# Kernel optimization log

Hardware: AMD Instinct MI355X
Metric: run time of the kernel (lower is better)

The kernel has to match this reference:

```python
"""Hybrid bidirectional encoder layer (parallel head groups, Hymba-style), applied to two request groups with the same weights.

Inputs:
  x_prompt (BATCH, SEQ, D_MODEL), x_sample (DEC_BATCH, DEC_SEQ, D_MODEL)
  c_prompt (BATCH, D_MODEL), c_sample (DEC_BATCH, D_MODEL)  per-sequence conditioning vectors
  per-layer weights stacked on a leading DEPTH axis.
Outputs: (y_prompt (BATCH, SEQ, D_MODEL), y_sample (DEC_BATCH, DEC_SEQ, D_MODEL)).

Per layer:
  adaLN: silu(c) @ w_ada + b_ada -> shift/scale/gate for the mixer and FFN sub-layers.
  mixer sub-layer: sandwich RMSNorm; one combined input projection whose columns are split into
    [pool channels | q low-rank latent | kv low-rank latent | shared rotary key];
    head group A: centred multi-scale mean pooling (windows 2,4,8,16) minus token, per-group linear, per-channel scale;
    head group B: bidirectional multi-head latent attention with decoupled rotary key;
    per-group output RMSNorm, concat, one output projection, post RMSNorm, gated residual add.
  FFN sub-layer: sandwich RMSNorm, adaLN modulation, SwiGLU, post RMSNorm, gated residual add.
"""
import jax, jax.numpy as jnp
from jax import lax

D_MODEL = 1024
BATCH = 8
SEQ = 8192
DEPTH = 1
DEC_BATCH = 1
DEC_SEQ = 16384

POOL_WIDTH = 256
POOL_WINDOWS = (2, 4, 8, 16)
N_POOL_GROUPS = 4
POOL_GROUP_DIM = POOL_WIDTH // N_POOL_GROUPS
N_HEADS = 6
QK_NOPE_DIM = 128
QK_ROPE_DIM = 64
QK_HEAD_DIM = QK_NOPE_DIM + QK_ROPE_DIM
V_HEAD_DIM = 128
ATTN_WIDTH = N_HEADS * V_HEAD_DIM
MIX_WIDTH = POOL_WIDTH + ATTN_WIDTH
Q_LORA_RANK = 384
KV_LORA_RANK = 256
IN_WIDTH = POOL_WIDTH + Q_LORA_RANK + KV_LORA_RANK + QK_ROPE_DIM
D_FF = -(-8 * D_MODEL // (3 * 256)) * 256
Q_BLOCK = 128
ROPE_THETA = 10000.0
EPS = 1e-6
N_MOD = 6


def rms_norm(x, g):
    xf = x.astype(jnp.float32)
    y = xf * lax.rsqrt(jnp.mean(xf * xf, axis=-1, keepdims=True) + EPS)
    return (y * g.astype(jnp.float32)).astype(x.dtype)


def rope_tables(S):
    inv_freq = ROPE_THETA ** (-jnp.arange(0, QK_ROPE_DIM, 2, dtype=jnp.float32) / QK_ROPE_DIM)
    ang = jnp.arange(S, dtype=jnp.float32)[:, None] * inv_freq[None, :]
    return jnp.cos(ang), jnp.sin(ang)


def apply_rope(x, cos, sin):
    half = QK_ROPE_DIM // 2
    x1, x2 = x[..., :half], x[..., half:]
    cos = cos.astype(x.dtype)
    sin = sin.astype(x.dtype)
    return jnp.concatenate([x1 * cos - x2 * sin, x2 * cos + x1 * sin], axis=-1)


def multiscale_pool(u, pool_w, pool_scale):
    B, S, _ = u.shape
    ug = u.astype(jnp.float32).reshape(B, S, N_POOL_GROUPS, POOL_GROUP_DIM)
    cs = jnp.concatenate([jnp.zeros((B, 1, N_POOL_GROUPS, POOL_GROUP_DIM), jnp.float32),
                          jnp.cumsum(ug, axis=1)], axis=1)
    t = jnp.arange(S)[:, None]
    w = jnp.array(POOL_WINDOWS, dtype=jnp.int32)[None, :]
    lo = jnp.clip(t - w // 2, 0, S)
    hi = jnp.clip(t + w - w // 2, 0, S)
    gidx = jnp.arange(N_POOL_GROUPS)[None, :]
    win_sum = cs[:, hi, gidx] - cs[:, lo, gidx]
    count = (hi - lo).astype(jnp.float32)[None, :, :, None]
    pooled = win_sum / count - ug
    mixed = jnp.einsum('bsgc,gcd->bsgd', pooled.astype(u.dtype), pool_w)
    return mixed.reshape(B, S, POOL_WIDTH) * pool_scale


def mla_attention(cq, ckv, k_pe, g_q_a, w_uq, g_kv_a, w_ukv):
    B, S, _ = cq.shape
    cos, sin = rope_tables(S)
    q = (rms_norm(cq, g_q_a) @ w_uq).reshape(B, S, N_HEADS, QK_HEAD_DIM)
    kv = (rms_norm(ckv, g_kv_a) @ w_ukv).reshape(B, S, N_HEADS, QK_NOPE_DIM + V_HEAD_DIM)
    scale = QK_HEAD_DIM ** -0.5
    q_nope = q[..., :QK_NOPE_DIM] * scale
    q_pe = apply_rope(q[..., QK_NOPE_DIM:], cos[:, None, :], sin[:, None, :]) * scale
    k_nope = kv[..., :QK_NOPE_DIM]
    v = kv[..., QK_NOPE_DIM:]
    k_rot = apply_rope(k_pe, cos, sin)
    nb = S // Q_BLOCK
    qn_b = q_nope.reshape(B, nb, Q_BLOCK, N_HEADS, QK_NOPE_DIM).transpose(1, 0, 2, 3, 4)
    qr_b = q_pe.reshape(B, nb, Q_BLOCK, N_HEADS, QK_ROPE_DIM).transpose(1, 0, 2, 3, 4)

    def block(args):
        qn, qr = args
        s = (jnp.einsum('bqhd,bkhd->bhqk', qn, k_nope)
             + jnp.einsum('bqhr,bkr->bhqk', qr, k_rot)).astype(jnp.float32)
        p = jax.nn.softmax(s, axis=-1).astype(v.dtype)
        return jnp.einsum('bhqk,bkhd->bqhd', p, v)

    o = lax.map(block, (qn_b, qr_b))
    return o.transpose(1, 0, 2, 3, 4).reshape(B, S, ATTN_WIDTH)


def encoder_layer(x, c, w_ada, b_ada, g_mix_pre, g_mix_post, w_in, pool_w, pool_scale,
                  g_q_a, w_uq, g_kv_a, w_ukv, g_pool_out, g_attn_out, w_out,
                  g_ffn_pre, g_ffn_post, w_gate, w_up, w_down):
    B, S, D = x.shape
    mod = (jax.nn.silu(c) @ w_ada + b_ada).reshape(B, N_MOD, 1, D)
    shift1, scale1, gate1 = mod[:, 0], mod[:, 1], mod[:, 2]
    shift2, scale2, gate2 = mod[:, 3], mod[:, 4], mod[:, 5]

    h = rms_norm(x, g_mix_pre) * (1 + scale1) + shift1
    z = h @ w_in
    u, cq, ckv, k_pe = jnp.split(
        z, [POOL_WIDTH, POOL_WIDTH + Q_LORA_RANK, POOL_WIDTH + Q_LORA_RANK + KV_LORA_RANK], axis=-1)
    pool_out = multiscale_pool(u, pool_w, pool_scale)
    attn_out = mla_attention(cq, ckv, k_pe, g_q_a, w_uq, g_kv_a, w_ukv)
    merged = jnp.concatenate([rms_norm(pool_out, g_pool_out),
                              rms_norm(attn_out, g_attn_out)], axis=-1) @ w_out
    x = x + gate1 * rms_norm(merged, g_mix_post)

    h = rms_norm(x, g_ffn_pre) * (1 + scale2) + shift2
    f = (jax.nn.silu(h @ w_gate) * (h @ w_up)) @ w_down
    return x + gate2 * rms_norm(f, g_ffn_post)


def setup_inputs(seed: int = 0) -> dict:
    key = jax.random.key(seed)
    ks = jax.random.split(key, 32)
    f32 = jnp.float32
    L = DEPTH

    def nrm(k, shape, scale):
        return jax.random.normal(k, shape, f32) * scale

    def gain(k, n):
        return 1.0 + 0.05 * jax.random.normal(k, (L, n), f32)

    return {
        'x_prompt': nrm(ks[0], (BATCH, SEQ, D_MODEL), 1.0),
        'x_sample': nrm(ks[1], (DEC_BATCH, DEC_SEQ, D_MODEL), 1.0),
        'c_prompt': nrm(ks[2], (BATCH, D_MODEL), 1.0),
        'c_sample': nrm(ks[3], (DEC_BATCH, D_MODEL), 1.0),
        'w_ada': nrm(ks[4], (L, D_MODEL, N_MOD * D_MODEL), D_MODEL ** -0.5),
        'b_ada': nrm(ks[5], (L, N_MOD * D_MODEL), 0.1),
        'g_mix_pre': gain(ks[6], D_MODEL),
        'g_mix_post': gain(ks[7], D_MODEL),
        'w_in': nrm(ks[8], (L, D_MODEL, IN_WIDTH), D_MODEL ** -0.5),
        'pool_w': nrm(ks[9], (L, N_POOL_GROUPS, POOL_GROUP_DIM, POOL_GROUP_DIM), POOL_GROUP_DIM ** -0.5),
        'pool_scale': gain(ks[10], POOL_WIDTH),
        'g_q_a': gain(ks[11], Q_LORA_RANK),
        'w_uq': nrm(ks[12], (L, Q_LORA_RANK, N_HEADS * QK_HEAD_DIM), Q_LORA_RANK ** -0.5),
        'g_kv_a': gain(ks[13], KV_LORA_RANK),
        'w_ukv': nrm(ks[14], (L, KV_LORA_RANK, N_HEADS * (QK_NOPE_DIM + V_HEAD_DIM)), KV_LORA_RANK ** -0.5),
        'g_pool_out': gain(ks[15], POOL_WIDTH),
        'g_attn_out': gain(ks[16], ATTN_WIDTH),
        'w_out': nrm(ks[17], (L, MIX_WIDTH, D_MODEL), MIX_WIDTH ** -0.5),
        'g_ffn_pre': gain(ks[18], D_MODEL),
        'g_ffn_post': gain(ks[19], D_MODEL),
        'w_gate': nrm(ks[20], (L, D_MODEL, D_FF), D_MODEL ** -0.5),
        'w_up': nrm(ks[21], (L, D_MODEL, D_FF), D_MODEL ** -0.5),
        'w_down': nrm(ks[22], (L, D_FF, D_MODEL), D_FF ** -0.5),
    }


def reference(x_prompt, x_sample, c_prompt, c_sample, w_ada, b_ada, g_mix_pre, g_mix_post,
              w_in, pool_w, pool_scale, g_q_a, w_uq, g_kv_a, w_ukv, g_pool_out, g_attn_out,
              w_out, g_ffn_pre, g_ffn_post, w_gate, w_up, w_down):
    def run(x, c):
        for l in range(DEPTH):
            x = encoder_layer(x, c, w_ada[l], b_ada[l], g_mix_pre[l], g_mix_post[l], w_in[l],
                              pool_w[l], pool_scale[l], g_q_a[l], w_uq[l], g_kv_a[l], w_ukv[l],
                              g_pool_out[l], g_attn_out[l], w_out[l], g_ffn_pre[l], g_ffn_post[l],
                              w_gate[l], w_up[l], w_down[l])
        return x

    y_prompt = run(x_prompt, c_prompt)
    y_sample = run(x_sample, c_sample)
    return (y_prompt, y_sample)
```

## Files before the change

kernel.hip:

```cpp
#include <hip/hip_runtime.h>
#include <hip/hip_cooperative_groups.h>
#include <cstdio>
#include <cstdint>
namespace cg = cooperative_groups;

#ifndef MK_PER_PHASE
#define MK_PER_PHASE 0
#endif

constexpr int DM = 1024, T_P = 65536, T_S = 16384, TT = T_P + T_S, SEQ_P = 8192, SEQ_S = 16384, NBATCH = 9;
constexpr int NH = 6, DQK = 192, DNOPE = 128, DROPE = 64, DV = 128, QLR = 384, KVLR = 256, DFF = 2816, POOLW = 256;
constexpr int LDQ_ = NH * DQK  , LDKV_ = NH * DNOPE  ;
constexpr float EPS = 1e-6f;
constexpr float QSCALE = 0.07216878364870322f * 1.4426950408889634f;

namespace pg8 {
#define PG8_LAS __attribute__((address_space(3)))
typedef unsigned short bf16_t;
typedef short bf16x8 __attribute__((ext_vector_type(8)));
typedef float f32x4 __attribute__((ext_vector_type(4)));
typedef unsigned u32x4 __attribute__((ext_vector_type(4)));
constexpr int BM = 256, BK = 64, HALF = 128, HTB = HALF * BK * 2  , STAGE_BYTES = 8 * HTB, NXCD = 8, WGM = 8;

__host__ __device__ __forceinline__ int lds_byte(int r, int c) { const int st = (r >> 4) * 2 + (c >> 5), rr = r & 15, cc = c & 31, ob = rr * 64 + cc * 2; return st * 1024 + (ob ^ (((ob >> 9) & 1) << 5)); }
// ... 403 lines not shown
#define VWAIT(N, f) asm volatile("s_waitcnt lgkmcnt(" #N ")" : "+v"(f.l0), "+v"(f.h0), "+v"(f.l1), "+v"(f.h1) :: "memory")
template <int H> __device__ __forceinline__ void pv_half(f32x16* o, int vb, bf16x8 paL, bf16x8 paH) {
  VFrag fa = pv_rd<H, 0>(vb), fb = pv_rd<H, 1>(vb);
  VWAIT(4, fa); pv_mma(o[0], fa, paL, paH);
  fa = pv_rd<H, 2>(vb);
  VWAIT(4, fb); pv_mma(o[1], fb, paL, paH);
  fb = pv_rd<H, 3>(vb);
  VWAIT(4, fa); pv_mma(o[2], fa, paL, paH);
  VWAIT(0, fb); pv_mma(o[3], fb, paL, paH);
}
#undef VWAIT

__device__ __forceinline__ void attn_unit(const bf16_t* __restrict__ Qb, const bf16_t* __restrict__ KNh, const bf16_t* __restrict__ KRs, const bf16_t* __restrict__ Vh,
                                          bf16_t* __restrict__ Ob, float* __restrict__ ssa, int seq, char* lds) {
  const int tid = threadIdx.x, wid = __builtin_amdgcn_readfirstlane(tid >> 6), lane = tid & 63, r32 = lane & 31, hi = lane >> 5;
  char* V_lds = lds + OFF_V; char* KN_lds = lds + OFF_KN; char* KR_lds = lds + OFF_KR;
  float* ws = (float*)(lds + OFF_WS) + wid * 64; float* li_l = ws; float* al_l = ws + 32;
  float m_reg = -1e30f, l_reg = 0; f32x16 o[4] = {}; bf16x8 qr[12];
  const bf16_t* Qw = Qb + (long)(wid * QBLK + r32) * LDQ + hi * 8;
#pragma unroll
  for (int d0 = 0; d0 < 12; ++d0) qr[d0] = *reinterpret_cast<const bf16x8*>(Qw + d0 * 16);
  const int vb0 = (int)(uintptr_t)V_lds + v_rd_base(lane);
  unsigned kn_off[2], v_off[2], kr_off;
#pragma unroll
  for (int i = 0; i < 2; ++i) {
    const int q = (wid * 2 + i) * 64 + lane;
    { const int row = q >> 4, c = (q & 15) ^ (row & 15); kn_off[i] = (unsigned)(row * LDKN * 2 + c * 16); }
    { const int sub = q >> 5, kk = (sub >> 2) * 8 + ((q & 31) >> 2), cc = (sub & 3) * 32 + (q & 3) * 8, k = (kk & ~0xC) | ((kk & 4) << 1) | ((kk & 8) >> 1);
      v_off[i] = (unsigned)(k * LDV * 2 + cc * 2); }
  }
  { const int q = wid * 64 + lane, row = q >> 3, c = (q & 7) ^ ((row >> 1) & 7); kr_off = (unsigned)(row * LDKR * 2 + c * 16); }
  typedef __attribute__((address_space(3))) unsigned lds_u32;
#define GLDS(gp, lp) __builtin_amdgcn_global_load_lds((const unsigned*)(gp), (lds_u32*)(lp), 16, 0, 0)
#define DMA_K(k0, s) do { const char* kb_ = (const char*)KNh + (size_t)(k0) * (LDKN * 2); const char* rb_ = (const char*)KRs + (size_t)(k0) * (LDKR * 2); \
    GLDS(kb_ + kn_off[0], KN_lds + (s) * SHM_KN + (wid * 2) * 1024); GLDS(kb_ + kn_off[1], KN_lds + (s) * SHM_KN + (wid * 2 + 1) * 1024); \
    GLDS(rb_ + kr_off, KR_lds + (s) * SHM_KR + wid * 1024); } while (0)
#define DMA_V(k0, off) do { const char* vb_ = (const char*)Vh + (size_t)(k0) * (LDV * 2); \
    GLDS(vb_ + v_off[0], V_lds + (off) + (wid * 2) * 1024); GLDS(vb_ + v_off[1], V_lds + (off) + (wid * 2 + 1) * 1024); } while (0)
#define RESC(a) do { if (__any((a) < 1.f)) { if (hi == 0) al_l[r32] = (a); asm volatile("s_waitcnt lgkmcnt(0)" ::: "memory"); \
    _Pragma("unroll") for (int d = 0; d < 4; ++d) _Pragma("unroll") for (int r = 0; r < 16; ++r) o[d][r] *= al_l[crow(r, hi)]; } } while (0)
  f32x16 p0, p1; float al0, al1; bf16x8 pa0, pa1, pa2, pa3; const int NT = seq / KVBLK;
#define STEP(b, j) do { \
    if ((j) + 1 < NT) { DMA_K(((j) + 1) * KVBLK, (b) ^ 1); DMA_V(((j) + 1) * KVBLK, ((b) ^ 1) * SHM_V); } SBAR(); \
    qkt_half<0>(p0, KN_lds + (b) * SHM_KN, KR_lds + (b) * SHM_KR, qr, r32, hi); SBAR(); \
    qkt_half<1>(p1, KN_lds + (b) * SHM_KN, KR_lds + (b) * SHM_KR, qr, r32, hi); sm_half(p0, m_reg, l_reg, al0, pa0, pa1); SBAR(); \
    RESC(al0); SBAR(); \
    pv_half<0>(o, vb0 + (b) * SHM_V, pa0, pa1); sm_half(p1, m_reg, l_reg, al1, pa2, pa3); SBAR(); \
    RESC(al1); SBAR(); \
    pv_half<1>(o, vb0 + (b) * SHM_V, pa2, pa3); \
    asm volatile("s_waitcnt vmcnt(0)" ::: "memory"); __syncthreads(); } while (0)
  DMA_K(0, 0); DMA_V(0, 0);
  asm volatile("s_waitcnt vmcnt(0)" ::: "memory"); __syncthreads();
#pragma unroll 1
  for (int j = 0; j < NT; j += 2) { STEP(0, j); STEP(1, j + 1); }
#undef STEP
  if (hi == 0) li_l[r32] = l_reg; asm volatile("s_waitcnt lgkmcnt(0)" ::: "memory");
  int zo = 0; asm volatile("" : "+v"(zo));
  bf16_t* Ow = Ob + (long)(wid * QBLK) * LDO; float* ssw = ssa + wid * QBLK;
#pragma unroll
  for (int r = 0; r < 16; ++r) { const int orow = crow(r, hi) + zo; const float rl = __builtin_amdgcn_rcpf(li_l[orow]); float s = 0.f;
#pragma unroll
    for (int d0 = 0; d0 < 4; ++d0) { const float v = o[d0][r] * rl; s += v * v; Ow[(long)orow * LDO + d0 * 32 + r32] = (bf16_t)(cvtpk(v, v) & 0xffffu); }
    s += __shfl_xor(s, 1); s += __shfl_xor(s, 2); s += __shfl_xor(s, 4); s += __shfl_xor(s, 8); s += __shfl_xor(s, 16);
    if (r32 == 0) atomicAdd(ssw + orow, s); }
  __syncthreads();
#undef GLDS
#undef DMA_K
#undef DMA_V
#undef RESC
}
#undef KSWZ
#undef KRSWZ
#undef SBAR
}

constexpr int NWAVES = 8, NTHREADS = 512;
constexpr size_t MiB = 1u << 20;
constexpr size_t WS_SS = 0;
constexpr size_t WS_MOD = 2 * MiB;
constexpr size_t WS_ROPE = 3 * MiB;
constexpr size_t WS_WIN = 7 * MiB, WS_WUQ = 9 * MiB, WS_WUKV = 10 * MiB, WS_WOUT = 11 * MiB, WS_WGU = 13 * MiB, WS_WD = 24 * MiB;
constexpr size_t WS_HB = 32 * MiB;
constexpr size_t WS_U = 192 * MiB, WS_CQ = 232 * MiB, WS_CKV = 292 * MiB, WS_KR = 332 * MiB;
constexpr size_t WS_Q = 342 * MiB, WS_KN = 522 * MiB, WS_V = 642 * MiB, WS_MX = 762 * MiB, WS_END = 922 * MiB;
constexpr size_t WS_MG = WS_Q;
constexpr size_t WS_ACT = WS_U;
constexpr size_t WS_F = WS_V;
static_assert(WS_ACT + (size_t)TT * DFF * 2 <= WS_F && WS_F + (size_t)TT * DM * 2 <= WS_END && WS_WD + (size_t)DM * DFF * 2 <= WS_HB, "d_ws map");
constexpr int LDS_BYTES = 147456;
constexpr int MISC_OFF = 131072 + 320;
constexpr size_t WS_BAR = 1835008;

#define LAS __attribute__((address_space(3)))
typedef unsigned short bf16;
typedef float f32x4 __attribute__((ext_vector_type(4)));
typedef unsigned v4u __attribute__((ext_vector_type(4)));
typedef unsigned v2u __attribute__((ext_vector_type(2)));
__device__ __forceinline__ unsigned pkbf(float lo, float hi) { unsigned r; asm volatile("v_cvt_pk_bf16_f32 %0, %1, %2" : "=v"(r) : "v"(lo), "v"(hi)); return r; }
__device__ __forceinline__ float bf2f(unsigned short b) { return __uint_as_float((unsigned)b << 16); }
__device__ __forceinline__ float wave_sum(float v) {
#pragma unroll
    for (int o = 1; o < 64; o <<= 1) v += __shfl_xor(v, o);
    return v;
}

struct Params { const float* in[23]; float* out; unsigned char* ws; int ph_lo, ph_hi; };
enum { I_XP = 0, I_XS, I_CP, I_CS, I_WADA, I_BADA, I_GMIXPRE, I_GMIXPOST, I_WIN, I_POOLW, I_POOLSCALE, I_GQA, I_WUQ, I_GKVA, I_WUKV, I_GPOOLOUT, I_GATTNOUT, I_WOUT, I_GFFNPRE, I_GFFNPOST, I_WGATE, I_WUP, I_WDOWN };

struct WSrc { const float* p; int col; };
__device__ __forceinline__ WSrc wmap(const Params& a, int mat, int n) {
    if (mat == 0) {
        if (n >= 960) return {nullptr, 0};
        if (n < 896) return {a.in[I_WIN], n};
        const int pp = n - 896, ch = pp >> 5, w = pp & 31, nn = w >> 4, i = 16 * ch + (w & 15); return {a.in[I_WIN], 896 + i + 32 * nn};
    } else if (mat == 1) {
        const int cc = n >> 5, w = n & 31; if (cc >= 36) return {nullptr, 0};
        const int h = cc / 6, j6 = cc - 6 * h;
        if (j6 < 4) return {a.in[I_WUQ], h * DQK + 32 * j6 + w};
        const int nn = w >> 4, i = 16 * (j6 - 4) + (w & 15); return {a.in[I_WUQ], h * DQK + DNOPE + i + 32 * nn};
    } else if (mat == 2) return {a.in[I_WUKV], n};
    else if (mat == 3) return {a.in[I_WOUT], n};
    else if (mat == 4) { const int cc = n >> 5, w = n & 31, nn = w >> 4; return {nn ? a.in[I_WUP] : a.in[I_WGATE], 16 * cc + (w & 15)}; }
    return {a.in[I_WDOWN], n};
}
__device__ __forceinline__ float wgain(const Params& a, int mat, int k) {
    if (mat == 1) return a.in[I_GQA][k];
    if (mat == 2) return a.in[I_GKVA][k];
    if (mat == 3) return k < POOLW ? a.in[I_GPOOLOUT][k] : a.in[I_GATTNOUT][k - POOLW];
    return 1.0f;
}
__device__ __forceinline__ void p0_transpose_item(const Params& a, int mat, int K, int Nsrc, int Ndst, bf16* WT, LAS float* scr, int item, int lane) {
    const int nblk = Ndst / 32, kb = item / nblk, nb = item % nblk, k0 = 64 * kb, n0 = 32 * nb;
    const WSrc s = wmap(a, mat, n0 + (lane & 31));
#pragma unroll 8
    for (int i = 0; i < 32; ++i) { const int kk = 2 * i + (lane >> 5); scr[kk * 33 + (lane & 31)] = s.p ? s.p[(size_t)(k0 + kk) * Nsrc + s.col] * wgain(a, mat, k0 + kk) : 0.f; }
    asm volatile("s_waitcnt lgkmcnt(0)" ::: "memory");
    const int c = lane & 7;
#pragma unroll
    for (int j = 0; j < 4; ++j) { const int n = (lane >> 3) + 8 * j; const LAS float* sp = scr + (8 * c) * 33 + n;
        v4u o; o.x = pkbf(sp[0 * 33], sp[1 * 33]); o.y = pkbf(sp[2 * 33], sp[3 * 33]); o.z = pkbf(sp[4 * 33], sp[5 * 33]); o.w = pkbf(sp[6 * 33], sp[7 * 33]);
        *(v4u*)(WT + (size_t)(n0 + n) * K + k0 + 8 * c) = o; }
    asm volatile("s_waitcnt lgkmcnt(0)" ::: "memory");
}
__constant__ double INV_FREQ[32] = {1.0, 0.7498942093324559, 0.5623413251903491, 0.4216965034285822, 0.31622776601683794, 0.23713737056616552, 0.1778279410038923, 0.1333521432163324,
    0.1, 0.07498942093324558, 0.05623413251903491, 0.042169650342858224, 0.03162277660168379, 0.023713737056616554, 0.01778279410038923, 0.01333521432163324,
    0.01, 0.007498942093324558, 0.005623413251903491, 0.004216965034285823, 0.0031622776601683794, 0.0023713737056616554, 0.0017782794100389228, 0.001333521432163324,
    0.001, 0.0007498942093324559, 0.0005623413251903491, 0.00042169650342858224, 0.00031622776601683794, 0.00023713737056616554, 0.00017782794100389227, 0.0001333521432163324};
__device__ __forceinline__ void rope_entry(float* dst, int s, int i) {
    const double ang = (double)s * INV_FREQ[i];
    const double q = __builtin_rint(ang * 0.6366197723675814);
    double r = __builtin_fma(-q, 1.5707963267948966, ang); r = __builtin_fma(-q, 6.123233995736766e-17, r);
    const double r2 = r * r;
    const double sn = r * (1.0 + r2 * (-1.0 / 6 + r2 * (1.0 / 120 + r2 * (-1.0 / 5040 + r2 * (1.0 / 362880 + r2 * (-1.0 / 39916800 + r2 * (1.0 / 6227020800.0)))))));
    const double cn = 1.0 + r2 * (-0.5 + r2 * (1.0 / 24 + r2 * (-1.0 / 720 + r2 * (1.0 / 40320 + r2 * (-1.0 / 3628800 + r2 * (1.0 / 479001600 + r2 * (-1.0 / 87178291200.0)))))));
    const int qi = (int)((long long)q & 3);
    const double c = (qi == 0) ? cn : (qi == 1) ? -sn : (qi == 2) ? -cn : sn;
    const double sv = (qi == 0) ? sn : (qi == 1) ? cn : (qi == 2) ? -sn : -cn;
    dst[0] = (float)c; dst[1] = (float)sv;
}
__device__ __forceinline__ void p0a_prologue(const Params& a, LAS unsigned char* lds) {
    const int tid = threadIdx.x, lane = tid & 63, wave = __builtin_amdgcn_readfirstlane(tid >> 6);
    unsigned char* ws = a.ws;
    const int G = gridDim.x, gw = blockIdx.x * NWAVES + wave, NGW = G * NWAVES, gt = blockIdx.x * NTHREADS + tid, NGT = G * NTHREADS;
    { f32x4* z = (f32x4*)(ws + WS_SS); for (int i = gt; i < 5 * TT / 4; i += NGT) z[i] = (f32x4){0.f, 0.f, 0.f, 0.f}; }
    { float* rt = (float*)(ws + WS_ROPE); for (int i = gt; i < SEQ_S * 32; i += NGT) rope_entry(rt + 2 * (size_t)i, i >> 5, i & 31); }
    {
        LAS float* scr = (LAS float*)(lds + wave * 16384);
        constexpr int I0 = 16 * 32, I1 = 6 * 40, I2 = 4 * 48, I3 = 16 * 32, I4 = 16 * 176, I5 = 44 * 32;
        constexpr int NITEMS = I0 + I1 + I2 + I3 + I4 + I5;
        for (int it = gw; it < NITEMS; it += NGW) {
            int r = it;
// ... 7 lines not shown
    }
    __syncthreads();
    for (int bb = blockIdx.x; bb < 96; bb += G) {
        float accb[NBATCH];
#pragma unroll
        for (int b = 0; b < NBATCH; ++b) accb[b] = 0.f;
        const float* wa = a.in[I_WADA] + bb * 64 + lane;
        for (int k0 = wave * 128; k0 < wave * 128 + 128; k0 += 16) {
            float w[16];
#pragma unroll
            for (int kk = 0; kk < 16; ++kk) w[kk] = wa[(size_t)(k0 + kk) * 6144];
#pragma unroll
            for (int kk = 0; kk < 16; ++kk) {
#pragma unroll
                for (int b = 0; b < NBATCH; ++b) { const float c = (b < 8) ? a.in[I_CP][b * DM + k0 + kk] : a.in[I_CS][k0 + kk]; accb[b] += (c / (1.0f + __expf(-c))) * w[kk]; } }
        }
        LAS float* red = (LAS float*)lds;
#pragma unroll
        for (int b = 0; b < NBATCH; ++b) red[(wave * NBATCH + b) * 64 + lane] = accb[b];
        __syncthreads();
        for (int idx = tid; idx < NBATCH * 64; idx += NTHREADS) { const int b = idx >> 6, l = idx & 63; float s = a.in[I_BADA][bb * 64 + l];
#pragma unroll
            for (int w = 0; w < 8; ++w) s += red[(w * NBATCH + b) * 64 + l];
            ((float*)(ws + WS_MOD))[b * 6144 + bb * 64 + l] = s; }
        __syncthreads();
    }
}

__device__ __forceinline__ const float* xrow_ptr(const Params& a, int t) { return t < T_P ? a.in[I_XP] + (size_t)t * DM : a.in[I_XS] + (size_t)(t - T_P) * DM; }
__device__ __forceinline__ int batch_of(int t) { return t < T_P ? (t >> 13) : 8; }
__device__ __forceinline__ void st4bf(bf16* p, f32x4 v) { v2u w; w.x = pkbf(v[0], v[1]); w.y = pkbf(v[2], v[3]); *(v2u*)p = w; }
__device__ __forceinline__ f32x4 ld4bf(const bf16* p) { const v2u w = *(const v2u*)p; return (f32x4){__uint_as_float(w.x << 16), __uint_as_float(w.x & 0xffff0000u), __uint_as_float(w.y << 16), __uint_as_float(w.y & 0xffff0000u)}; }

__device__ __forceinline__ void wave_sum2(float& a, float& b) {
#pragma unroll
    for (int o = 1; o < 64; o <<= 1) { const float ta = __shfl_xor(a, o), tb = __shfl_xor(b, o); a += ta; b += tb; }
}
__device__ __forceinline__ float ssq4(f32x4 v) { return (v[0] * v[0] + v[1] * v[1]) + (v[2] * v[2] + v[3] * v[3]); }
#define ROWS_SETUP const int tid = threadIdx.x, lane = tid & 63, wave = __builtin_amdgcn_readfirstlane(tid >> 6); \
    const int NGW = gridDim.x * NWAVES, gw = blockIdx.x * NWAVES + wave, per = (((TT + NGW - 1) / NGW) + 1) & ~1, t_lo = gw * per, t_hi = min(TT, t_lo + per); (void)tid;
__device__ __forceinline__ void p0b_rows(const Params& a) {
    ROWS_SETUP
    const float* mod = (const float*)(a.ws + WS_MOD); bf16* HB = (bf16*)(a.ws + WS_HB);
    int bcur = -1; f32x4 A0[4], S1[4];
    for (int t = t_lo; t < t_hi; t += 2) {
        const int b = batch_of(t);
        if (b != bcur) { bcur = b;
#pragma unroll
            for (int j = 0; j < 4; ++j) { const int c = 4 * lane + 256 * j; const f32x4 g = *(const f32x4*)(a.in[I_GMIXPRE] + c), sc = *(const f32x4*)(mod + b * 6144 + 1024 + c);
                A0[j] = g * (sc + 1.0f); S1[j] = *(const f32x4*)(mod + b * 6144 + c); } }
        const f32x4* xr = (const f32x4*)xrow_ptr(a, t) + lane; f32x4 v[2][4]; float s0 = 0.f, s1 = 0.f;
#pragma unroll
        for (int j = 0; j < 4; ++j) { v[0][j] = xr[64 * j]; v[1][j] = xr[256 + 64 * j]; }
#pragma unroll
        for (int j = 0; j < 4; ++j) { s0 += ssq4(v[0][j]); s1 += ssq4(v[1][j]); }
        wave_sum2(s0, s1);
        const float r0 = 1.0f / sqrtf(s0 * (1.0f / DM) + EPS), r1 = 1.0f / sqrtf(s1 * (1.0f / DM) + EPS);
#pragma unroll
        for (int j = 0; j < 4; ++j) { st4bf(HB + (size_t)t * DM + 4 * lane + 256 * j, v[0][j] * r0 * A0[j] + S1[j]); st4bf(HB + (size_t)(t + 1) * DM + 4 * lane + 256 * j, v[1][j] * r1 * A0[j] + S1[j]); }
    }
}
__device__ __forceinline__ void p6_rows(const Params& a) {
    ROWS_SETUP
    const float* mod = (const float*)(a.ws + WS_MOD); bf16* HB = (bf16*)(a.ws + WS_HB); const bf16* MG = (const bf16*)(a.ws + WS_MG);
    const float* ssm = (const float*)(a.ws + WS_SS) + 3 * (size_t)TT;
    int bcur = -1; f32x4 A1[4], B2[4], S2[4];
    for (int t = t_lo; t < t_hi; t += 2) {
        const int b = batch_of(t);
        if (b != bcur) { bcur = b;
#pragma unroll
            for (int j = 0; j < 4; ++j) { const int c = 4 * lane + 256 * j;
                A1[j] = *(const f32x4*)(mod + b * 6144 + 2048 + c) * *(const f32x4*)(a.in[I_GMIXPOST] + c);
                B2[j] = *(const f32x4*)(a.in[I_GFFNPRE] + c) * (*(const f32x4*)(mod + b * 6144 + 4096 + c) + 1.0f);
                S2[j] = *(const f32x4*)(mod + b * 6144 + 3072 + c); } }
        const float rm0 = 1.0f / sqrtf(ssm[t] * (1.0f / DM) + EPS), rm1 = 1.0f / sqrtf(ssm[t + 1] * (1.0f / DM) + EPS);
        const f32x4* xr = (const f32x4*)xrow_ptr(a, t) + lane; f32x4 v[2][4], mg[2][4]; float s0 = 0.f, s1 = 0.f;
#pragma unroll
        for (int j = 0; j < 4; ++j) { v[0][j] = xr[64 * j]; v[1][j] = xr[256 + 64 * j];
            mg[0][j] = ld4bf(MG + (size_t)t * DM + 4 * lane + 256 * j); mg[1][j] = ld4bf(MG + (size_t)(t + 1) * DM + 4 * lane + 256 * j); }
#pragma unroll
        for (int j = 0; j < 4; ++j) { v[0][j] = v[0][j] + A1[j] * (mg[0][j] * rm0); v[1][j] = v[1][j] + A1[j] * (mg[1][j] * rm1); s0 += ssq4(v[0][j]); s1 += ssq4(v[1][j]); }
        wave_sum2(s0, s1);
        const float r0 = 1.0f / sqrtf(s0 * (1.0f / DM) + EPS), r1 = 1.0f / sqrtf(s1 * (1.0f / DM) + EPS);
        f32x4* orow = (f32x4*)(a.out + (size_t)t * DM) + lane;
#pragma unroll
        for (int j = 0; j < 4; ++j) { orow[64 * j] = v[0][j]; orow[256 + 64 * j] = v[1][j];
            st4bf(HB + (size_t)t * DM + 4 * lane + 256 * j, v[0][j] * r0 * B2[j] + S2[j]); st4bf(HB + (size_t)(t + 1) * DM + 4 * lane + 256 * j, v[1][j] * r1 * B2[j] + S2[j]); }
    }
}
__device__ __forceinline__ void p9_rows(const Params& a) {
    ROWS_SETUP
    const float* mod = (const float*)(a.ws + WS_MOD); const bf16* FB = (const bf16*)(a.ws + WS_F);
    const float* ssf = (const float*)(a.ws + WS_SS) + 4 * (size_t)TT;
    int bcur = -1; f32x4 A2[4];
    for (int t = t_lo; t < t_hi; t += 2) {
        const int b = batch_of(t);
        if (b != bcur) { bcur = b;
#pragma unroll
            for (int j = 0; j < 4; ++j) { const int c = 4 * lane + 256 * j; A2[j] = *(const f32x4*)(mod + b * 6144 + 5120 + c) * *(const f32x4*)(a.in[I_GFFNPOST] + c); } }
        const float rf0 = 1.0f / sqrtf(ssf[t] * (1.0f / DM) + EPS), rf1 = 1.0f / sqrtf(ssf[t + 1] * (1.0f / DM) + EPS);
        f32x4* orow = (f32x4*)(a.out + (size_t)t * DM) + lane; f32x4 x1[2][4], f[2][4];
#pragma unroll
        for (int j = 0; j < 4; ++j) { x1[0][j] = orow[64 * j]; x1[1][j] = orow[256 + 64 * j];
            f[0][j] = ld4bf(FB + (size_t)t * DM + 4 * lane + 256 * j); f[1][j] = ld4bf(FB + (size_t)(t + 1) * DM + 4 * lane + 256 * j); }
#pragma unroll
        for (int j = 0; j < 4; ++j) { orow[64 * j] = x1[0][j] + A2[j] * (f[0][j] * rf0); orow[256 + 64 * j] = x1[1][j] + A2[j] * (f[1][j] * rf1); }
    }
}
#undef ROWS_SETUP

__device__ __forceinline__ void pool_phase(const Params& a, LAS unsigned char* lds) {
    const int tid = threadIdx.x, lane = tid & 63, wave = __builtin_amdgcn_readfirstlane(tid >> 6);
    const bf16* U = (const bf16*)(a.ws + WS_U); bf16* MX = (bf16*)(a.ws + WS_MX); const float* ssa = (const float*)(a.ws + WS_SS) + 2 * (size_t)TT;
    LAS float* ps = (LAS float*)lds;
    LAS float* ssl = (LAS float*)(lds + 65536);
    LAS unsigned char* us = lds + 65536 + 1024;
    const int g = wave & 3, half = wave >> 2, d = lane;
    float wreg[64];
#pragma unroll
    for (int c = 0; c < 64; ++c) wreg[c] = a.in[I_POOLW][g * 4096 + c * 64 + d];
    const float pscale = a.in[I_POOLSCALE][64 * g + d];
    for (int tile = blockIdx.x; tile < TT / 64; tile += gridDim.x) {
        const int t0 = tile * 64, sb = t0 < T_P ? (t0 & ~(SEQ_P - 1)) : T_P, se = t0 < T_P ? sb + SEQ_P : TT;
#pragma unroll
        for (int it = 0; it < 5; ++it) { const int idx = tid + NTHREADS * it, rl = idx >> 5, ch8 = idx & 31, tr = t0 - 8 + rl;
            if (tr >= sb && tr < se) *(LAS v4u*)(us + rl * 512 + ch8 * 16) = *(const v4u*)(U + (size_t)tr * POOLW + ch8 * 8); }
        __syncthreads();
#pragma unroll 1
        for (int it = 0; it < 4; ++it) {
            const int idx = tid + NTHREADS * it, tl = idx >> 5, ch8 = idx & 31, t = t0 + tl, w = 2 << (ch8 >> 3);
            const int lo = max(t - (w >> 1), sb), hi = min(t + w - (w >> 1), se);
            float sum[8];
#pragma unroll
            for (int e = 0; e < 8; ++e) sum[e] = 0.f;
            for (int j = lo; j < hi; ++j) { const v4u q = *(const LAS v4u*)(us + (j - t0 + 8) * 512 + ch8 * 16);
#pragma unroll
                for (int e = 0; e < 4; ++e) { sum[2 * e] += __uint_as_float(q[e] << 16); sum[2 * e + 1] += __uint_as_float(q[e] & 0xffff0000u); } }
            const v4u q = *(const LAS v4u*)(us + (tl + 8) * 512 + ch8 * 16); const float inv = 1.0f / (float)(hi - lo);
            f32x4 o0, o1;
#pragma unroll
            for (int e = 0; e < 2; ++e) { o0[2 * e] = sum[2 * e] * inv - __uint_as_float(q[e] << 16); o0[2 * e + 1] = sum[2 * e + 1] * inv - __uint_as_float(q[e] & 0xffff0000u);
                o1[2 * e] = sum[4 + 2 * e] * inv - __uint_as_float(q[2 + e] << 16); o1[2 * e + 1] = sum[5 + 2 * e] * inv - __uint_as_float(q[2 + e] & 0xffff0000u); }
            *(LAS f32x4*)(ps + tl * 256 + ch8 * 8) = o0; *(LAS f32x4*)(ps + tl * 256 + ch8 * 8 + 4) = o1;
        }
        __syncthreads();
        float o[32];
#pragma unroll
        for (int tt = 0; tt < 32; ++tt) { const int tl = half * 32 + tt; float acc = 0.f;
#pragma unroll
            for (int c4 = 0; c4 < 16; ++c4) { const f32x4 pv = *(const LAS f32x4*)(ps + tl * 256 + g * 64 + c4 * 4);
                acc += pv[0] * wreg[4 * c4] + pv[1] * wreg[4 * c4 + 1] + pv[2] * wreg[4 * c4 + 2] + pv[3] * wreg[4 * c4 + 3]; }
            o[tt] = acc * pscale; const float s = wave_sum(o[tt] * o[tt]);
            if (lane == 0) ssl[g * 64 + tl] = s; }
        __syncthreads();
#pragma unroll
        for (int tt = 0; tt < 32; ++tt) { const int tl = half * 32 + tt, t = t0 + tl;
            const float f = sqrtf(ssa[t] * (1.0f / (NH * DV)) + EPS) / sqrtf(((ssl[tl] + ssl[64 + tl]) + (ssl[128 + tl] + ssl[192 + tl])) * (1.0f / POOLW) + EPS);
            MX[(size_t)t * DM + 64 * g + d] = (bf16)(pkbf(o[tt] * f, 0.f) & 0xffffu); }
        __syncthreads();
    }
}
#define XB_TMO      128
#define XB_XCNT(j)  (256  + 64 * (j))
#define XB_XSUB(j)  (1280 + 64 * (j))
#define XB_XGEN(j)  (2304 + 64 * (j))
#define XB_TOP      3328
#define XB_TOPGEN   3392
#define XCD_BAR_WORDS 3456
#define XB_SPIN_CAP (1u << 18)

__device__ __forceinline__ unsigned xb_ld(unsigned* p)              { return __hip_atomic_load(p, __ATOMIC_RELAXED, __HIP_MEMORY_SCOPE_AGENT); }
__device__ __forceinline__ unsigned xb_add(unsigned* p, unsigned v) { return __hip_atomic_fetch_add(p, v, __ATOMIC_RELAXED, __HIP_MEMORY_SCOPE_AGENT); }
__device__ __forceinline__ unsigned xb_xcc_id() { return (unsigned)__builtin_amdgcn_s_getreg((3 << 11) | 20) & 0xFu; }
#define XB_SPIN(cond, bar) do { unsigned _sp = 0; while (cond) { __builtin_amdgcn_s_sleep(1); \
    if ((++_sp & 255u) == 0u) { if (xb_ld(&(bar)[XB_TMO])) break; if (_sp > XB_SPIN_CAP) { atomicAdd(&(bar)[XB_TMO], 1u); break; } } } } while (0)

struct XcdBarrier {
    unsigned* bar; unsigned x;
    volatile LAS unsigned* st;
};

__device__ __forceinline__ XcdBarrier xcd_barrier_post(unsigned* bar, volatile LAS unsigned* st) {
    XcdBarrier b; b.bar = bar; b.x = xb_xcc_id(); b.st = st;
    if (threadIdx.x == 0) { const unsigned rank_ = xb_add(&bar[XB_XCNT(b.x)], 1u); st[4] = b.x; st[5] = rank_; }
    return b;
}
__device__ __forceinline__ void xcd_barrier_complete(unsigned* bar, unsigned x, unsigned& nloc, unsigned& nx) {
    const unsigned G = gridDim.x * gridDim.y * gridDim.z;
    unsigned sum, cnt, mine, sp = 0u;
    for (;;) {
        sum = 0u; cnt = 0u; mine = 0u;
#pragma unroll
        for (unsigned j = 0; j < 16; ++j) { const unsigned c = xb_ld(&bar[XB_XCNT(j)]); sum += c; cnt += (c > 0u) ? 1u : 0u; mine = (j == x) ? c : mine; }
        if (sum == G) break;
        __builtin_amdgcn_s_sleep(1);
        if ((++sp & 255u) == 0u) { if (xb_ld(&bar[XB_TMO])) break; if (sp > XB_SPIN_CAP) { atomicAdd(&bar[XB_TMO], 1u); break; } }
    }
    nloc = mine > 0u ? mine : 1u; nx = cnt > 0u ? cnt : 1u;
}

__device__ __forceinline__ void xcd_barrier(const XcdBarrier& b) {
    asm volatile("s_waitcnt vmcnt(0)" ::: "memory");
    __syncthreads();
    if (threadIdx.x == 0) {
        unsigned* bar = b.bar;
        __builtin_amdgcn_s_waitcnt(0);
        unsigned nloc = b.st[0], nx = b.st[1];
        if (nloc == 0u) { xcd_barrier_complete(bar, b.x, nloc, nx); b.st[0] = nloc; b.st[1] = nx; }
        const unsigned old = xb_add(&bar[XB_XSUB(b.x)], 1u);
        const unsigned gen = old / nloc;
        if (old + 1u == (gen + 1u) * nloc) {
            __builtin_amdgcn_fence(__ATOMIC_RELEASE, "agent");
            asm volatile("s_waitcnt vmcnt(0)" ::: "memory");
            const unsigned og = xb_add(&bar[XB_TOP], 1u);
            const unsigned tg = og / nx;
            if (og + 1u == (tg + 1u) * nx) xb_add(&bar[XB_TOPGEN], 1u);
            else XB_SPIN(xb_ld(&bar[XB_TOPGEN]) == tg, bar);
            __builtin_amdgcn_fence(__ATOMIC_ACQUIRE, "agent");
            xb_add(&bar[XB_XGEN(b.x)], 1u);
            asm volatile("s_waitcnt vmcnt(0)" ::: "memory");
        } else {
            XB_SPIN(xb_ld(&bar[XB_XGEN(b.x)]) == gen, bar);
            __builtin_amdgcn_fence(__ATOMIC_ACQUIRE, "agent");
            asm volatile("s_waitcnt vmcnt(0)" ::: "memory");
        }
    }
    __syncthreads();
}

constexpr int N_PHASES = 10;
__device__ __forceinline__ void attn_phase(const Params& a, unsigned char* lds, bool placed) {
    const att::bf16_t* Q = (const att::bf16_t*)(a.ws + WS_Q); const att::bf16_t* KN = (const att::bf16_t*)(a.ws + WS_KN); const att::bf16_t* KR = (const att::bf16_t*)(a.ws + WS_KR);
    const att::bf16_t* V = (const att::bf16_t*)(a.ws + WS_V); att::bf16_t* MX = (att::bf16_t*)(a.ws + WS_MX); float* ssa = (float*)(a.ws + WS_SS) + 2 * (size_t)TT;
    const int G = gridDim.x;
    int x = blockIdx.x & 7, cu = blockIdx.x >> 3;
    if (G == 256 && placed) {
        const unsigned* barw = (const unsigned*)(a.ws + WS_BAR); bool ok = true;
        for (int j = 0; j < 8; ++j) ok = ok && (__hip_atomic_load(barw + XB_XCNT(j), __ATOMIC_RELAXED, __HIP_MEMORY_SCOPE_AGENT) == 32u);
        volatile LAS unsigned* M = (volatile LAS unsigned*)((LAS unsigned char*)lds + MISC_OFF);
        if (ok && M[12] < 8u && M[13] < 32u) { x = (int)M[12]; cu = (int)M[13]; }
    }
    const int ns = x < 4 ? 2 : 1, np = x < 4 ? 5 : 7, p0 = x < 4 ? 5 * x : 20 + 7 * (x - 4);
    const int nunits = (G == 256) ? ns + np : ((TT / 256) * NH - (int)blockIdx.x + G - 1) / G;
    for (int i = 0; i < nunits; ++i) {
        int row0, k0, h, seq;
        if (G == 256) {
            if (i < ns) { h = x < 4 ? x : 4 + ((x - 4) >> 1); const int qb = x < 4 ? cu + 32 * i : ((x - 4) & 1) * 32 + cu; row0 = T_P + qb * 256; k0 = T_P; seq = SEQ_S; }
            else { const int p = p0 + (i - ns), sq = p / NH; h = p - sq * NH; row0 = sq * SEQ_P + cu * 256; k0 = sq * SEQ_P; seq = SEQ_P; }
        } else { const int uidx = blockIdx.x + i * G, rb = uidx / NH; h = uidx - rb * NH; row0 = rb * 256; k0 = row0 < T_P ? (row0 & ~(SEQ_P - 1)) : T_P; seq = row0 < T_P ? SEQ_P : SEQ_S; }
        att::attn_unit(Q + (size_t)row0 * LDQ_ + h * DQK, KN + (size_t)k0 * LDKV_ + h * DNOPE, KR + (size_t)k0 * DROPE, V + (size_t)k0 * LDKV_ + h * DV,
                       MX + (size_t)row0 * DM + POOLW + h * DV, ssa + row0, seq, (char*)lds);
    }
}

__global__ void __launch_bounds__(NTHREADS, 2) enc_fwd(Params a) {
    extern __shared__ __attribute__((aligned(16))) unsigned char lds_raw[];
    LAS unsigned char* lds = (LAS unsigned char*)lds_raw;
    const int lo = a.ph_lo, hi = a.ph_hi, G = gridDim.x;
    unsigned char* ws = a.ws;
    float* SS = (float*)(ws + WS_SS);
#define IN(k) (lo <= (k) && (k) < hi)
    unsigned* barw = (unsigned*)(ws + WS_BAR);
    volatile LAS unsigned* MISC = (volatile LAS unsigned*)(lds + MISC_OFF);
    if (threadIdx.x < 16) MISC[threadIdx.x] = 0u;
    if (IN(0) && IN(1) && blockIdx.x == 0) for (int i = threadIdx.x; i < XCD_BAR_WORDS; i += NTHREADS) barw[i] = 0u;
    __syncthreads();
    XcdBarrier xb; xb.bar = barw; xb.x = 0; xb.st = MISC + 8;
#define SEAM(k) do { if (IN(k) && IN((k) + 1)) { if ((k) == 0) { cg::this_grid().sync(); xb = xcd_barrier_post(barw, MISC + 8); } else xcd_barrier(xb); } } while (0)
    if (IN(0)) { p0a_prologue(a, lds); } SEAM(0);
    if (IN(1)) { p0b_rows(a); } SEAM(1);
    if (IN(2)) {
        pg8::Gemm g{(const pg8::bf16_t*)(ws + WS_HB), (const pg8::bf16_t*)(ws + WS_WIN), TT, 1024, DM}; pg8::StaticOrder S; S.init(TT, 1024, G, (int)blockIdx.x);
        pg8::EpiZ E{(pg8::bf16_t*)(ws + WS_U), (pg8::bf16_t*)(ws + WS_CQ), (pg8::bf16_t*)(ws + WS_CKV), (pg8::bf16_t*)(ws + WS_KR), SS, SS + TT, (const float*)(ws + WS_ROPE)};
        pg8::gemm_phase<pg8::EpiZ, pg8::StaticOrder, true, true>(lds, g, S, E);
    } SEAM(2);
    if (IN(3)) {
        { pg8::Gemm g{(const pg8::bf16_t*)(ws + WS_CQ), (const pg8::bf16_t*)(ws + WS_WUQ), TT, 1280, QLR}; pg8::StaticOrder S; S.init(TT, 1280, G, (int)blockIdx.x);
          pg8::EpiQ E{(pg8::bf16_t*)(ws + WS_Q), SS, (const float*)(ws + WS_ROPE)};
          pg8::gemm_phase<pg8::EpiQ, pg8::StaticOrder, true, true>(lds, g, S, E); }
        { pg8::Gemm g{(const pg8::bf16_t*)(ws + WS_CKV), (const pg8::bf16_t*)(ws + WS_WUKV), TT, 1536, KVLR}; pg8::StaticOrder S; S.init(TT, 1536, G, (int)blockIdx.x);
          pg8::EpiKV E{(pg8::bf16_t*)(ws + WS_KN), (pg8::bf16_t*)(ws + WS_V), SS + TT};
          pg8::gemm_phase<pg8::EpiKV, pg8::StaticOrder, true, true>(lds, g, S, E); }
    } SEAM(3);
    if (IN(4)) { attn_phase(a, lds_raw, IN(0) && IN(1)); } SEAM(4);
    if (IN(5)) { pool_phase(a, lds); } SEAM(5);
    if (IN(6)) {
        pg8::Gemm g{(const pg8::bf16_t*)(ws + WS_MX), (const pg8::bf16_t*)(ws + WS_WOUT), TT, DM, DM}; pg8::StaticOrder S; S.init(TT, DM, G, (int)blockIdx.x);
        pg8::EpiRowScaleSS E{(pg8::bf16_t*)(ws + WS_MG), SS + 2 * (size_t)TT, 1.0f / (NH * DV), SS + 3 * (size_t)TT};
        pg8::gemm_phase<pg8::EpiRowScaleSS, pg8::StaticOrder, true, true>(lds, g, S, E);
    } SEAM(6);
    if (IN(7)) { p6_rows(a); } SEAM(7);
    if (IN(8)) {
        pg8::Gemm g{(const pg8::bf16_t*)(ws + WS_HB), (const pg8::bf16_t*)(ws + WS_WGU), TT, 2 * DFF, DM}; pg8::StaticOrder S; S.init(TT, 2 * DFF, G, (int)blockIdx.x);
        pg8::EpiGU E{(pg8::bf16_t*)(ws + WS_ACT)};
        pg8::gemm_phase<pg8::EpiGU, pg8::StaticOrder, true, true>(lds, g, S, E);
    } SEAM(8);
    if (IN(9)) {
        pg8::Gemm g{(const pg8::bf16_t*)(ws + WS_ACT), (const pg8::bf16_t*)(ws + WS_WD), TT, DM, DFF}; pg8::StaticOrder S; S.init(TT, DM, G, (int)blockIdx.x);
        pg8::EpiRowScaleSS E{(pg8::bf16_t*)(ws + WS_F), nullptr, 0.f, SS + 4 * (size_t)TT};
        pg8::gemm_phase<pg8::EpiRowScaleSS, pg8::StaticOrder, true, true>(lds, g, S, E);
    } SEAM(9);
    if (IN(10)) { p9_rows(a); }
#undef IN
#undef SEAM
}

extern "C" void kernel_launch(void* const* d_in, const int* in_sizes, int n_in, void* d_out, int out_size, void* d_ws, size_t ws_size, hipStream_t stream) {
    static int grid = 0;
    if (grid == 0) {
        if (n_in != 23 || out_size != TT * DM || ws_size < WS_END) { fprintf(stderr, "kernel_launch: unexpected shapes: n_in %d out %d ws %zu (need %zu)\n", n_in, out_size, ws_size, (size_t)WS_END); grid = -1; return; }
        int dev = 0, cus = 0, per_cu = 0;
        if (hipGetDevice(&dev) != hipSuccess || hipDeviceGetAttribute(&cus, hipDeviceAttributeMultiprocessorCount, dev) != hipSuccess) { grid = -1; return; }
        if (hipFuncSetAttribute((const void*)enc_fwd, hipFuncAttributeMaxDynamicSharedMemorySize, LDS_BYTES) != hipSuccess) { fprintf(stderr, "kernel_launch: hipFuncSetAttribute failed\n"); grid = -1; return; }
        if (hipOccupancyMaxActiveBlocksPerMultiprocessor(&per_cu, (const void*)enc_fwd, NTHREADS, LDS_BYTES) != hipSuccess || per_cu < 1) per_cu = 1;
        (void)hipGetLastError();
        grid = cus;
    }
    if (grid < 0) return;
    Params p{};
    for (int i = 0; i < 23; ++i) p.in[i] = (const float*)d_in[i];
    p.out = (float*)d_out; p.ws = (unsigned char*)d_ws;
#if MK_PER_PHASE
    for (int ph = 0; ph <= N_PHASES; ++ph) { p.ph_lo = ph; p.ph_hi = ph + 1; hipLaunchKernelGGL(enc_fwd, dim3(grid), dim3(NTHREADS), LDS_BYTES, stream, p); }
#else
    p.ph_lo = 0; p.ph_hi = N_PHASES + 1;
    void* args[] = {&p};
    hipError_t e = hipLaunchCooperativeKernel((const void*)enc_fwd, dim3(grid), dim3(NTHREADS), args, LDS_BYTES, stream);
    if (e != hipSuccess) fprintf(stderr, "kernel_launch: cooperative launch failed: %s (grid %d)\n", hipGetErrorString(e), grid);
#endif
}
```

Measured before the change: 5.856 ms.

## Drop intermediate fp32 residual store and recompute it in final row pass

The mixer-residual row pass no longer writes the fp32 intermediate x1 to the output. The final FFN row pass instead recomputes x1 from the input row, the mixer output MG and its row norm before adding the FFN branch. Workspace buffers are remapped so MX and F reuse the HB region, with MG moved to its own slot, which keeps the buffers live at the same time from overlapping. The XCD-aware attention placement remap is removed in favour of static blockIdx mapping. The goal is to cut one fp32 write and one fp32 read of the full activation, at the cost of re-reading x and MG in the last pass and losing the placement remap.

```diff
diff --git a/kernel.hip b/kernel.hip
--- a/kernel.hip
+++ b/kernel.hip
@@ -509,11 +509,12 @@
 constexpr size_t WS_WIN = 7 * MiB, WS_WUQ = 9 * MiB, WS_WUKV = 10 * MiB, WS_WOUT = 11 * MiB, WS_WGU = 13 * MiB, WS_WD = 24 * MiB;
 constexpr size_t WS_HB = 32 * MiB;
 constexpr size_t WS_U = 192 * MiB, WS_CQ = 232 * MiB, WS_CKV = 292 * MiB, WS_KR = 332 * MiB;
-constexpr size_t WS_Q = 342 * MiB, WS_KN = 522 * MiB, WS_V = 642 * MiB, WS_MX = 762 * MiB, WS_END = 922 * MiB;
-constexpr size_t WS_MG = WS_Q;
+constexpr size_t WS_Q = 342 * MiB, WS_KN = 522 * MiB, WS_V = 642 * MiB, WS_END = 922 * MiB;
+constexpr size_t WS_MX = WS_HB;
+constexpr size_t WS_MG = 762 * MiB;
 constexpr size_t WS_ACT = WS_U;
-constexpr size_t WS_F = WS_V;
-static_assert(WS_ACT + (size_t)TT * DFF * 2 <= WS_F && WS_F + (size_t)TT * DM * 2 <= WS_END && WS_WD + (size_t)DM * DFF * 2 <= WS_HB, "d_ws map");
+constexpr size_t WS_F = WS_HB;
+static_assert(WS_ACT + (size_t)TT * DFF * 2 <= WS_MG && WS_MG + (size_t)TT * DM * 2 <= WS_END && WS_HB + (size_t)TT * DM * 2 <= WS_ACT && WS_WD + (size_t)DM * DFF * 2 <= WS_HB, "d_ws map");
 constexpr int LDS_BYTES = 147456;
 constexpr int MISC_OFF = 131072 + 320;
 constexpr size_t WS_BAR = 1835008;
@@ -687,29 +688,33 @@
         for (int j = 0; j < 4; ++j) { v[0][j] = v[0][j] + A1[j] * (mg[0][j] * rm0); v[1][j] = v[1][j] + A1[j] * (mg[1][j] * rm1); s0 += ssq4(v[0][j]); s1 += ssq4(v[1][j]); }
         wave_sum2(s0, s1);
         const float r0 = 1.0f / sqrtf(s0 * (1.0f / DM) + EPS), r1 = 1.0f / sqrtf(s1 * (1.0f / DM) + EPS);
-        f32x4* orow = (f32x4*)(a.out + (size_t)t * DM) + lane;
-#pragma unroll
-        for (int j = 0; j < 4; ++j) { orow[64 * j] = v[0][j]; orow[256 + 64 * j] = v[1][j];
+#pragma unroll
+        for (int j = 0; j < 4; ++j) {
             st4bf(HB + (size_t)t * DM + 4 * lane + 256 * j, v[0][j] * r0 * B2[j] + S2[j]); st4bf(HB + (size_t)(t + 1) * DM + 4 * lane + 256 * j, v[1][j] * r1 * B2[j] + S2[j]); }
     }
 }
 __device__ __forceinline__ void p9_rows(const Params& a) {
     ROWS_SETUP
-    const float* mod = (const float*)(a.ws + WS_MOD); const bf16* FB = (const bf16*)(a.ws + WS_F);
-    const float* ssf = (const float*)(a.ws + WS_SS) + 4 * (size_t)TT;
-    int bcur = -1; f32x4 A2[4];
+    const float* mod = (const float*)(a.ws + WS_MOD); const bf16* FB = (const bf16*)(a.ws + WS_F); const bf16* MG = (const bf16*)(a.ws + WS_MG);
+    const float* ssm = (const float*)(a.ws + WS_SS) + 3 * (size_t)TT; const float* ssf = (const float*)(a.ws + WS_SS) + 4 * (size_t)TT;
+    int bcur = -1; f32x4 A1[4], A2[4];
     for (int t = t_lo; t < t_hi; t += 2) {
         const int b = batch_of(t);
         if (b != bcur) { bcur = b;
 #pragma unroll
-            for (int j = 0; j < 4; ++j) { const int c = 4 * lane + 256 * j; A2[j] = *(const f32x4*)(mod + b * 6144 + 5120 + c) * *(const f32x4*)(a.in[I_GFFNPOST] + c); } }
+            for (int j = 0; j < 4; ++j) { const int c = 4 * lane + 256 * j;
+                A1[j] = *(const f32x4*)(mod + b * 6144 + 2048 + c) * *(const f32x4*)(a.in[I_GMIXPOST] + c);
+                A2[j] = *(const f32x4*)(mod + b * 6144 + 5120 + c) * *(const f32x4*)(a.in[I_GFFNPOST] + c); } }
+        const float rm0 = 1.0f / sqrtf(ssm[t] * (1.0f / DM) + EPS), rm1 = 1.0f / sqrtf(ssm[t + 1] * (1.0f / DM) + EPS);
         const float rf0 = 1.0f / sqrtf(ssf[t] * (1.0f / DM) + EPS), rf1 = 1.0f / sqrtf(ssf[t + 1] * (1.0f / DM) + EPS);
-        f32x4* orow = (f32x4*)(a.out + (size_t)t * DM) + lane; f32x4 x1[2][4], f[2][4];
-#pragma unroll
-        for (int j = 0; j < 4; ++j) { x1[0][j] = orow[64 * j]; x1[1][j] = orow[256 + 64 * j];
+        const f32x4* xr = (const f32x4*)xrow_ptr(a, t) + lane; f32x4* orow = (f32x4*)(a.out + (size_t)t * DM) + lane; f32x4 v[2][4], mg[2][4], f[2][4];
+#pragma unroll
+        for (int j = 0; j < 4; ++j) { v[0][j] = xr[64 * j]; v[1][j] = xr[256 + 64 * j];
+            mg[0][j] = ld4bf(MG + (size_t)t * DM + 4 * lane + 256 * j); mg[1][j] = ld4bf(MG + (size_t)(t + 1) * DM + 4 * lane + 256 * j);
             f[0][j] = ld4bf(FB + (size_t)t * DM + 4 * lane + 256 * j); f[1][j] = ld4bf(FB + (size_t)(t + 1) * DM + 4 * lane + 256 * j); }
 #pragma unroll
-        for (int j = 0; j < 4; ++j) { orow[64 * j] = x1[0][j] + A2[j] * (f[0][j] * rf0); orow[256 + 64 * j] = x1[1][j] + A2[j] * (f[1][j] * rf1); }
+        for (int j = 0; j < 4; ++j) { const f32x4 x10 = v[0][j] + A1[j] * (mg[0][j] * rm0), x11 = v[1][j] + A1[j] * (mg[1][j] * rm1);
+            orow[64 * j] = x10 + A2[j] * (f[0][j] * rf0); orow[256 + 64 * j] = x11 + A2[j] * (f[1][j] * rf1); }
     }
 }
 #undef ROWS_SETUP
@@ -787,7 +792,7 @@
 
 __device__ __forceinline__ XcdBarrier xcd_barrier_post(unsigned* bar, volatile LAS unsigned* st) {
     XcdBarrier b; b.bar = bar; b.x = xb_xcc_id(); b.st = st;
-    if (threadIdx.x == 0) { const unsigned rank_ = xb_add(&bar[XB_XCNT(b.x)], 1u); st[4] = b.x; st[5] = rank_; }
+    if (threadIdx.x == 0) (void)xb_add(&bar[XB_XCNT(b.x)], 1u);
     return b;
 }
 __device__ __forceinline__ void xcd_barrier_complete(unsigned* bar, unsigned x, unsigned& nloc, unsigned& nx) {
@@ -834,17 +839,11 @@
 }
 
 constexpr int N_PHASES = 10;
-__device__ __forceinline__ void attn_phase(const Params& a, unsigned char* lds, bool placed) {
+__device__ __forceinline__ void attn_phase(const Params& a, unsigned char* lds) {
     const att::bf16_t* Q = (const att::bf16_t*)(a.ws + WS_Q); const att::bf16_t* KN = (const att::bf16_t*)(a.ws + WS_KN); const att::bf16_t* KR = (const att::bf16_t*)(a.ws + WS_KR);
     const att::bf16_t* V = (const att::bf16_t*)(a.ws + WS_V); att::bf16_t* MX = (att::bf16_t*)(a.ws + WS_MX); float* ssa = (float*)(a.ws + WS_SS) + 2 * (size_t)TT;
     const int G = gridDim.x;
-    int x = blockIdx.x & 7, cu = blockIdx.x >> 3;
-    if (G == 256 && placed) {
-        const unsigned* barw = (const unsigned*)(a.ws + WS_BAR); bool ok = true;
-        for (int j = 0; j < 8; ++j) ok = ok && (__hip_atomic_load(barw + XB_XCNT(j), __ATOMIC_RELAXED, __HIP_MEMORY_SCOPE_AGENT) == 32u);
-        volatile LAS unsigned* M = (volatile LAS unsigned*)((LAS unsigned char*)lds + MISC_OFF);
-        if (ok && M[12] < 8u && M[13] < 32u) { x = (int)M[12]; cu = (int)M[13]; }
-    }
+    const int x = blockIdx.x & 7, cu = blockIdx.x >> 3;
     const int ns = x < 4 ? 2 : 1, np = x < 4 ? 5 : 7, p0 = x < 4 ? 5 * x : 20 + 7 * (x - 4);
     const int nunits = (G == 256) ? ns + np : ((TT / 256) * NH - (int)blockIdx.x + G - 1) / G;
     for (int i = 0; i < nunits; ++i) {
@@ -887,7 +886,7 @@
           pg8::EpiKV E{(pg8::bf16_t*)(ws + WS_KN), (pg8::bf16_t*)(ws + WS_V), SS + TT};
           pg8::gemm_phase<pg8::EpiKV, pg8::StaticOrder, true, true>(lds, g, S, E); }
     } SEAM(3);
-    if (IN(4)) { attn_phase(a, lds_raw, IN(0) && IN(1)); } SEAM(4);
+    if (IN(4)) { attn_phase(a, lds_raw); } SEAM(4);
     if (IN(5)) { pool_phase(a, lds); } SEAM(5);
     if (IN(6)) {
         pg8::Gemm g{(const pg8::bf16_t*)(ws + WS_MX), (const pg8::bf16_t*)(ws + WS_WOUT), TT, DM, DM}; pg8::StaticOrder S; S.init(TT, DM, G, (int)blockIdx.x);
```

New measurement: 5.827 ms. Within noise of the previous version (-0.5%).
